# Performance work log

Measured on AMD Instinct MI355X. Metric: run time of the kernel, lower is better.

The kernel has to match this reference:

```python
import math
import jax, jax.numpy as jnp
from jax import lax
import numpy as np

D_MODEL = 1024
BATCH = 1
SEQ = 16384
DEPTH = 4
DEC_BATCH = 16
DEC_SEQ = 32
PAST_LEN = 1024

CHUNK = 64
N_EVEN = (DEPTH + 1) // 2
N_ODD = DEPTH // 2
H_A = 8
DA = 64
VA = 2 * DA
WA = H_A * VA
H_B = 8
DH_B = 128
WB = H_B * DH_B
D_RNN = 2 * D_MODEL
H_C = 16
BW = D_RNN // H_C
CONV_W = 4
C_RG = 8.0
QB = 128
EPS = 1e-6


def rmsnorm(x, w):
    xf = x.astype(jnp.float32)
    y = xf * lax.rsqrt(jnp.mean(xf * xf, axis=-1, keepdims=True) + EPS)
    return (y * w.astype(jnp.float32)).astype(x.dtype)


def adaln(x, c, norm_w, w_ada, b_ada):
    mod = jax.nn.silu(c) @ w_ada + b_ada
    shift, scale, gate = jnp.split(mod, 3, axis=-1)
    h = rmsnorm(x, norm_w) * (1 + scale[:, None, :]) + shift[:, None, :]
    return h, gate[:, None, :]


def diff_weights(s, lam):
    p = jax.nn.softmax(s, axis=-1)
    return p[:, :, 0] - lam * p[:, :, 1]


def diff_attn_prompt(q, k, v, lam):
    B, S = q.shape[:2]
    nq = S // QB
    key_chunk = jnp.arange(S) // CHUNK
    q_blocks = q.reshape(B, nq, QB, H_A, 2, DA).swapaxes(0, 1)
    starts = jnp.arange(nq) * QB

    def block(args):
        qb, start = args
        s = jnp.einsum('bqhcd,bkhcd->bhcqk', qb, k).astype(jnp.float32) * DA ** -0.5
        q_chunk = (start + jnp.arange(QB)) // CHUNK
        s = jnp.where(key_chunk[None, :] <= q_chunk[:, None], s, -jnp.inf)
        a = diff_weights(s, lam).astype(v.dtype)
        return jnp.einsum('bhqk,bkhe->bqhe', a, v)

    o = lax.map(block, (q_blocks, starts))
    return o.swapaxes(0, 1).reshape(B, S, H_A, VA)


def diff_attn_sample(q, k_all, v_all, lam):
    s = jnp.einsum('bqhcd,bkhcd->bhcqk', q, k_all).astype(jnp.float32) * DA ** -0.5
    a = diff_weights(s, lam).astype(v_all.dtype)
    return jnp.einsum('bhqk,bkhe->bqhe', a, v_all)


def mlstm_chunk(state, q, k, v, ig, lf):
    f32 = jnp.float32
    c0, n0, m0 = (t.astype(f32) for t in state)
    q, k, v = q.astype(f32), k.astype(f32), v.astype(f32)
    L = q.shape[1]
    b = jnp.cumsum(lf.astype(f32), axis=1).transpose(0, 2, 1)
    igt = ig.astype(f32).transpose(0, 2, 1)
    causal = jnp.tril(jnp.ones((L, L), dtype=bool))
    dmat = jnp.where(causal, b[..., :, None] - b[..., None, :] + igt[..., None, :], -jnp.inf)
    m_t = jnp.maximum(b + m0[..., None], jnp.max(dmat, axis=-1))
    w = jnp.exp(dmat - m_t[..., None])
    inter = jnp.exp(b + m0[..., None] - m_t)
    s = jnp.einsum('bthd,bshd->bhts', q, k) * w
    num = (jnp.einsum('bhts,bshe->bthe', s, v)
           + inter.transpose(0, 2, 1)[..., None] * jnp.einsum('bthd,bhde->bthe', q, c0))
    den = jnp.sum(s, axis=-1) + inter * jnp.einsum('bthd,bhd->bht', q, n0)
    denom = jnp.maximum(jnp.abs(den), jnp.exp(-m_t)).transpose(0, 2, 1)[..., None]
    h = num / denom
    b_last = b[..., -1]
    m_last = m_t[..., -1]
    ws = jnp.exp(b_last[..., None] - b + igt - m_last[..., None])
    decay = jnp.exp(b_last + m0 - m_last)
    c_new = decay[..., None, None] * c0 + jnp.einsum('bhs,bshd,bshe->bhde', ws, k, v)
    n_new = decay[..., None] * n0 + jnp.einsum('bhs,bshd->bhd', ws, k)
    return (c_new, n_new, m_last), h


def mlstm_prompt(q, k, v, ig, lf):
    B, S, H, Dh = q.shape
    nc = S // CHUNK

    def to_chunks(t):
        return t.reshape((B, nc, CHUNK) + t.shape[2:]).swapaxes(0, 1)

    init = (jnp.zeros((B, H, Dh, Dh), jnp.float32), jnp.zeros((B, H, Dh), jnp.float32),
            jnp.zeros((B, H), jnp.float32))

    def step(state, xs):
        return mlstm_chunk(state, *xs)

    state, h = lax.scan(step, init, (to_chunks(q), to_chunks(k), to_chunks(v), to_chunks(ig), to_chunks(lf)))
    return state, h.swapaxes(0, 1).reshape(B, S, H, Dh)


def causal_conv(xr, buf, w, b):
    T = xr.shape[1]
    xpad = jnp.concatenate([buf.astype(xr.dtype), xr], axis=1)
    y = sum(xpad[:, j:j + T] * w[j] for j in range(CONV_W)) + b
    return y, xpad[:, -(CONV_W - 1):]


def rglru(xc, wa, ba, wx, bx, lam, h0):
    f32 = jnp.float32
    B, T, _ = xc.shape
    xf = xc.astype(f32)
    xh = xf.reshape(B, T, H_C, BW)
    r = jax.nn.sigmoid(jnp.einsum('bthi,hij->bthj', xh, wa.astype(f32)).reshape(B, T, D_RNN) + ba.astype(f32))
    i = jax.nn.sigmoid(jnp.einsum('bthi,hij->bthj', xh, wx.astype(f32)).reshape(B, T, D_RNN) + bx.astype(f32))
    log_a = -C_RG * jax.nn.softplus(-lam.astype(f32)) * r
    a = jnp.exp(log_a)
    u = jnp.sqrt(-jnp.expm1(2.0 * log_a)) * (i * xf)
    u = u.at[:, 0].add(a[:, 0] * h0.astype(f32))
    _, hs = lax.associative_scan(lambda l, rr: (l[0] * rr[0], rr[0] * l[1] + rr[1]), (a, u), axis=1)
    return hs


def even_layer(h, li, e, p, cache):
    B, T, _ = h.shape
    sizes = (WA, WA, WA, WA, WB, WB, WB, WB, WB, H_B, H_B)
    proj = h @ p['w_in_even'][e]
    qa, ka, va, za, qb, kb, vb, ob, zb, ig, fg = jnp.split(proj, np.cumsum(sizes)[:-1].tolist(), axis=-1)
    qa = qa.reshape(B, T, H_A, 2, DA)
    ka = ka.reshape(B, T, H_A, 2, DA)
    va = va.reshape(B, T, H_A, VA)
    lam_init = 0.8 - 0.6 * math.exp(-0.3 * li)
    f32 = jnp.float32
    lam = (jnp.exp(jnp.sum(p['lambda_q1'][e].astype(f32) * p['lambda_k1'][e].astype(f32)))
           - jnp.exp(jnp.sum(p['lambda_q2'][e].astype(f32) * p['lambda_k2'][e].astype(f32))) + lam_init)
    if cache is None:
        oa = diff_attn_prompt(qa, ka, va, lam)
    else:
        k_past, v_past, c0, n0, m0 = cache
        oa = diff_attn_sample(qa, jnp.concatenate([k_past, ka], axis=1),
                              jnp.concatenate([v_past, va], axis=1), lam)
    oa = (rmsnorm(oa, p['subln_w'][e]) * (1.0 - lam_init)).reshape(B, T, WA) * jax.nn.silu(za)
    qb = qb.reshape(B, T, H_B, DH_B)
    kb = kb.reshape(B, T, H_B, DH_B) * DH_B ** -0.5
    vb = vb.reshape(B, T, H_B, DH_B)
    bg = p['b_gates_even'][e]
    ig = ig + bg[:H_B]
    lf = jax.nn.log_sigmoid((fg + bg[H_B:]).astype(f32))
    if cache is None:
        (c_new, n_new, m_new), hb = mlstm_prompt(qb, kb, vb, ig, lf)
    else:
        (c_new, n_new, m_new), hb = mlstm_chunk((c0, n0, m0), qb, kb, vb, ig, lf)
    hb = jax.nn.sigmoid(ob.astype(f32)).reshape(B, T, H_B, DH_B) * hb
    hb = rmsnorm(hb, p['mh_norm_w'][e].reshape(H_B, DH_B)).astype(h.dtype).reshape(B, T, WB)
    hb = hb * jax.nn.silu(zb)
    y = jnp.concatenate([oa, hb], axis=-1) @ p['w_out_even'][e]
    return y, (ka, va, c_new, n_new, m_new)


def odd_layer(h, o, p, cache):
    B, T, _ = h.shape
    xr, zr = jnp.split(h @ p['w_in_odd'][o], 2, axis=-1)
    if cache is None:
        buf = jnp.zeros((B, CONV_W - 1, D_RNN), h.dtype)
        h0 = jnp.zeros((B, D_RNN), jnp.float32)
    else:
        buf, h0 = cache
    xc, conv_state = causal_conv(xr, buf, p['conv_w'][o], p['conv_b'][o])
    hr = rglru(xc, p['rg_wa'][o], p['rg_ba'][o], p['rg_wx'][o], p['rg_bx'][o], p['rg_lambda'][o], h0)
    y = (hr.astype(h.dtype) * jax.nn.silu(zr)) @ p['w_out_odd'][o]
    return y, (conv_state, hr[:, -1])


def trunk(x, c, p, cache):
    even_states, odd_states = [], []
    for li in range(DEPTH):
        h, gate = adaln(x, c, p['norm_w'][li], p['w_ada'][li], p['b_ada'][li])
        if li % 2 == 0:
            e = li // 2
            lc = None if cache is None else (cache['k'][e], cache['v'][e], cache['c'][e], cache['n'][e], cache['m'][e])
            y, st = even_layer(h, li, e, p, lc)
            even_states.append(st)
        else:
            o = li // 2
            lc = None if cache is None else (cache['conv'][o], cache['h'][o])
            y, st = odd_layer(h, o, p, lc)
            odd_states.append(st)
        x = x + gate * y.astype(x.dtype)
    ev = [jnp.stack(s) for s in zip(*even_states)]
    od = [jnp.stack(s) for s in zip(*odd_states)]
    return rmsnorm(x, p['final_w']), ev, od


def setup_inputs(seed: int = 0) -> dict:
    key = jax.random.key(seed)
    ks = iter(jax.random.split(key, 48))
    D = D_MODEL

    def nrm(shape, s):
        return jax.random.normal(next(ks), shape, jnp.float32) * s

    u = jax.random.uniform(next(ks), (N_ODD, D_RNN), jnp.float32, 0.9, 0.999)
    sg = u ** (1.0 / C_RG)
    return {
        'x_prompt': nrm((BATCH, SEQ, D), 1.0),
        'x_sample': nrm((DEC_BATCH, DEC_SEQ, D), 1.0),
        'c_prompt': nrm((BATCH, D), 1.0),
        'c_sample': nrm((DEC_BATCH, D), 1.0),
        'cache_k': nrm((N_EVEN, DEC_BATCH, PAST_LEN, H_A, 2, DA), 1.0),
        'cache_v': nrm((N_EVEN, DEC_BATCH, PAST_LEN, H_A, VA), 1.0),
        'state_mlstm_c': nrm((N_EVEN, DEC_BATCH, H_B, DH_B, DH_B), 0.1),
        'state_mlstm_n': nrm((N_EVEN, DEC_BATCH, H_B, DH_B), 0.1),
        'state_mlstm_m': nrm((N_EVEN, DEC_BATCH, H_B), 0.5),
        'state_conv': nrm((N_ODD, DEC_BATCH, CONV_W - 1, D_RNN), 1.0),
        'state_rglru': nrm((N_ODD, DEC_BATCH, D_RNN), 0.5),
        'norm_w': 1.0 + nrm((DEPTH, D), 0.02),
        'w_ada': nrm((DEPTH, D, 3 * D), 0.5 * D ** -0.5),
        'b_ada': nrm((DEPTH, 3 * D), 0.01),
        'w_in_even': nrm((N_EVEN, D, 4 * WA + 5 * WB + 2 * H_B), D ** -0.5),
        'b_gates_even': jnp.concatenate([nrm((N_EVEN, H_B), 0.1),
                                         jnp.broadcast_to(jnp.linspace(3.0, 6.0, H_B), (N_EVEN, H_B)) + nrm((N_EVEN, H_B), 0.1)], axis=-1),
        'lambda_q1': nrm((N_EVEN, DA), 0.1),
        'lambda_k1': nrm((N_EVEN, DA), 0.1),
        'lambda_q2': nrm((N_EVEN, DA), 0.1),
        'lambda_k2': nrm((N_EVEN, DA), 0.1),
        'subln_w': 1.0 + nrm((N_EVEN, VA), 0.02),
        'mh_norm_w': 1.0 + nrm((N_EVEN, WB), 0.02),
        'w_out_even': nrm((N_EVEN, WA + WB, D), (WA + WB) ** -0.5),
        'w_in_odd': nrm((N_ODD, D, 2 * D_RNN), D ** -0.5),
        'conv_w': nrm((N_ODD, CONV_W, D_RNN), CONV_W ** -0.5),
        'conv_b': nrm((N_ODD, D_RNN), 0.01),
        'rg_wa': nrm((N_ODD, H_C, BW, BW), BW ** -0.5),
        'rg_ba': nrm((N_ODD, D_RNN), 0.01),
        'rg_wx': nrm((N_ODD, H_C, BW, BW), BW ** -0.5),
        'rg_bx': nrm((N_ODD, D_RNN), 0.01),
        'rg_lambda': jnp.log(sg) - jnp.log1p(-sg),
        'w_out_odd': nrm((N_ODD, D_RNN, D), D_RNN ** -0.5),
        'final_w': 1.0 + nrm((D,), 0.02),
    }


def reference(x_prompt, x_sample, c_prompt, c_sample, cache_k, cache_v, state_mlstm_c, state_mlstm_n,
              state_mlstm_m, state_conv, state_rglru, norm_w, w_ada, b_ada, w_in_even, b_gates_even,
              lambda_q1, lambda_k1, lambda_q2, lambda_k2, subln_w, mh_norm_w, w_out_even, w_in_odd,
              conv_w, conv_b, rg_wa, rg_ba, rg_wx, rg_bx, rg_lambda, w_out_odd, final_w):
    p = dict(norm_w=norm_w, w_ada=w_ada, b_ada=b_ada, w_in_even=w_in_even, b_gates_even=b_gates_even,
             lambda_q1=lambda_q1, lambda_k1=lambda_k1, lambda_q2=lambda_q2, lambda_k2=lambda_k2,
             subln_w=subln_w, mh_norm_w=mh_norm_w, w_out_even=w_out_even, w_in_odd=w_in_odd,
# ... rest of the reference not shown
```

## Files before the change

kernel.hip:

```cpp
#include <hip/hip_runtime.h>
#include <hip/hip_cooperative_groups.h>
#include <cstdio>
#include <cstring>
namespace cg = cooperative_groups;

#ifndef MEGA
#define MEGA 1
#endif
#ifndef PM
#define PM 0xffff
#endif
#ifndef REP
#define REP 0
#endif
#ifndef REPA
#define REPA 0
#endif

#define LAS __attribute__((address_space(3)))
typedef unsigned short u16;
typedef unsigned int u32;
using bf16x8 = __attribute__((ext_vector_type(8))) short;
using f32x4 = __attribute__((ext_vector_type(4))) float;
using u32x4 = __attribute__((ext_vector_type(4))) unsigned int;
// ... 266 lines not shown
  }
}

template <int EPI, int BM>
__device__ void gemm_phase(int wv, PRM p, char* smem, const u16* __restrict__ A, int lda,
                           const u16* __restrict__ Bt, int ldb, int K, int ntn, int li) {
  constexpr int MT = BM / 32;
  constexpr int NA = BM / 64;
  constexpr int STG = (BM + 128) * 64;
  constexpr int NM = NT / BM;
  const int tid = tid_opaque(wv), lane = tid & 63, w = tid >> 6;
  const int wr = w >> 1, wc = w & 1, l15 = lane & 15, q4 = lane >> 4;
  const int total = NM * ntn;
  const int nloc = gridDim.x >> 3;
  const int nk = K >> 5;
  const int gk = (0x1320 >> ((lane >> 4) * 4)) & 3;
  const int dsw = ((lane & 3) ^ gk) * 8;
  const int fk = (0x1320 >> ((l15 >> 2) * 4)) & 3;
  const int po = (q4 ^ fk) * 16;
  for (int it = 0;; ++it) {
    const int base = it * 8 * nloc;
    if (base >= total) break;
    const int Lidx = (it * 8 + (blockIdx.x & 7)) * nloc + (blockIdx.x >> 3);
    if (Lidx >= total) continue;
    const int g = Lidx / (8 * ntn), r = Lidx - g * 8 * ntn;
    const int gsz = min(8, NM - g * 8);
    const int tm = g * 8 + r % gsz, tn = r / gsz;
    const int m0 = tm * BM, n0 = tn * 128;
    f32x4 acc[MT][4];
#pragma unroll
    for (int m = 0; m < MT; ++m)
#pragma unroll
      for (int n = 0; n < 4; ++n) acc[m][n] = f32x4{0.f, 0.f, 0.f, 0.f};
    const u16* Ag = A + (size_t)(m0 + w * NA * 16 + (lane >> 2)) * lda + dsw;
    const u16* Bg = Bt + (size_t)(n0 + w * 32 + (lane >> 2)) * ldb + dsw;
#define G_DMA(KT, ST)                                                                              \
  {                                                                                                \
    _Pragma("unroll") for (int i = 0; i < NA; ++i)                                                 \
      __builtin_amdgcn_global_load_lds((const unsigned*)(Ag + (size_t)(i * 16) * lda + (KT) * 32), \
          (LAS unsigned*)(smem + (ST) * STG + (w * NA + i) * 1024 + lane * 16), 16, 0, 0);         \
    _Pragma("unroll") for (int i = 0; i < 2; ++i)                                                  \
      __builtin_amdgcn_global_load_lds((const unsigned*)(Bg + (size_t)(i * 16) * ldb + (KT) * 32),   \
          (LAS unsigned*)(smem + (ST) * STG + BM * 64 + (w * 2 + i) * 1024 + lane * 16), 16, 0, 0); \
  }
    asm volatile("s_waitcnt vmcnt(0)" ::: "memory");
    __syncthreads();
    constexpr int NS = (BM == 256) ? 3 : 4;
    G_DMA(0, 0)
    G_DMA(1, 1)
    if (NS == 4) { G_DMA(2, 2) }
    int st = 0;
    for (int kt = 0; kt < nk; ++kt) {
      const int rem = nk - 1 - kt;
      if (BM == 256) {
        if (rem >= 1) asm volatile("s_waitcnt vmcnt(6)" ::: "memory");
        else asm volatile("s_waitcnt vmcnt(0)" ::: "memory");
      } else {
        if (rem >= 2) asm volatile("s_waitcnt vmcnt(8)" ::: "memory");
        else if (rem == 1) asm volatile("s_waitcnt vmcnt(4)" ::: "memory");
        else asm volatile("s_waitcnt vmcnt(0)" ::: "memory");
      }
      __builtin_amdgcn_s_barrier();
      if (kt + NS - 1 < nk) {
        const int s2 = (st >= 1) ? st - 1 : NS - 1;
        G_DMA(kt + NS - 1, s2)
      }
      __builtin_amdgcn_sched_barrier(0);
      const char* cA = smem + st * STG + (wr * (BM / 2) + l15) * 64 + po;
      const char* cB = smem + st * STG + BM * 64 + (wc * 64 + l15) * 64 + po;
      bf16x8 af[MT], bfr[4];
      const unsigned aA = (unsigned)(size_t)(LAS const char*)cA, aB = (unsigned)(size_t)(LAS const char*)cB;
#pragma unroll
      for (int m = 0; m < MT; ++m)
        asm volatile("ds_read_b128 %0, %1 offset:%2" : "=v"(af[m]) : "v"(aA), "i"(m * 16 * 64));
#pragma unroll
      for (int n = 0; n < 4; ++n)
        asm volatile("ds_read_b128 %0, %1 offset:%2" : "=v"(bfr[n]) : "v"(aB), "i"(n * 16 * 64));
      if (MT == 8)
        asm volatile("s_waitcnt lgkmcnt(0)" : "+v"(af[0]), "+v"(af[1]), "+v"(af[2]), "+v"(af[3]), "+v"(af[MT - 4]), "+v"(af[MT - 3]),
                     "+v"(af[MT - 2]), "+v"(af[MT - 1]), "+v"(bfr[0]), "+v"(bfr[1]), "+v"(bfr[2]), "+v"(bfr[3]));
      else
        asm volatile("s_waitcnt lgkmcnt(0)" : "+v"(af[0]), "+v"(af[1]), "+v"(af[2]), "+v"(af[3]), "+v"(bfr[0]), "+v"(bfr[1]),
                     "+v"(bfr[2]), "+v"(bfr[3]));

#pragma unroll
      for (int m = 0; m < MT; ++m)
#pragma unroll
        for (int n = 0; n < 4; ++n) acc[m][n] = mfma16(af[m], bfr[n], acc[m][n]);

      st = (st == NS - 1) ? 0 : st + 1;
    }
#undef G_DMA
#pragma unroll
    for (int m = 0; m < MT; ++m)
#pragma unroll
      for (int n = 0; n < 4; ++n)
        gemm_store<EPI>(p, li, m0 + wr * (BM / 2) + m * 16 + q4 * 4, n0 + wc * 64 + n * 16 + l15, acc[m][n]);
  }
}

template <int NQT, bool SAMPLE>
__device__ void attn_item(int wv, PRM p, char* smem, int ei, int h, int idx, float lam, float lam_init) {
  const int tid = tid_opaque(wv), lane = tid & 63, w = tid >> 6;
  const int c = w & 1, qh = w >> 1, l15 = lane & 15, q4 = lane >> 4;
  u16* sK = (u16*)smem;
  u16* sV = sK + 64 * 136;
  const u16* Qg = p.PROJ;
  const u16* Kg = p.PROJ + (size_t)1 * NT * 1024;
  const u16* Vtg = p.PROJ + (size_t)2 * NT * 1024;
  const u16* Zg = p.PROJ + (size_t)3 * NT * 1024;
  constexpr int QW = NQT * 16;
  const int tokq0 = SAMPLE ? SP + idx * 32 : idx * 64;
  u16* sQ = sV + 128 * 72;
#pragma unroll
  for (int i = 0; i < NQT * 2; ++i) {
    const int id = tid + i * 256;
    *(u32x4*)(sQ + (id >> 4) * 136 + (id & 15) * 8) =
        *(const u32x4*)(Qg + (size_t)(tokq0 + (id >> 4)) * 1024 + h * 128 + (id & 15) * 8);
  }
  f32x4 o[8][NQT];
  float m_run[NQT], l_run[NQT];
#pragma unroll
  for (int qt = 0; qt < NQT; ++qt) {
    m_run[qt] = -1e30f; l_run[qt] = 0.f;
#pragma unroll
    for (int et = 0; et < 8; ++et) o[et][qt] = f32x4{0.f, 0.f, 0.f, 0.f};
  }
  const int nkt = SAMPLE ? 17 : idx + 1;
  const float SC = 0.125f * 1.4426950408889634f;
  u32x4 rk[4], rv[4];
  float4 fk[8], fv[8];
  if (SAMPLE) {
    const float* ck = p.in[4] + ((size_t)(ei * 16 + idx) * 1024) * 1024 + h * 128;
    const float* cv = p.in[5] + ((size_t)(ei * 16 + idx) * 1024) * 1024 + h * 128;
#pragma unroll
    for (int i = 0; i < 8; ++i) {
      const int id = tid + i * 256;
      fk[i] = *(const float4*)(ck + (size_t)(id >> 5) * 1024 + (id & 31) * 4);
      fv[i] = *(const float4*)(cv + (size_t)(id & 63) * 1024 + (id >> 6) * 4);
    }
  }
  if (!SAMPLE) {
#pragma unroll
    for (int i = 0; i < 4; ++i) {
      const int id = tid + i * 256;
      rk[i] = *(const u32x4*)(Kg + (size_t)(0 * 64 + (id >> 4)) * 1024 + h * 128 + (id & 15) * 8);
      rv[i] = *(const u32x4*)(Vtg + (size_t)(h * 128 + (id >> 3)) * NT + 0 * 64 + (id & 7) * 8);
    }
  }
  for (int kt = 0; kt < nkt; ++kt) {
    __syncthreads();
    int nmt = 4;
    if (!SAMPLE) {
#pragma unroll
      for (int i = 0; i < 4; ++i) {
        const int id = tid + i * 256;
        *(u32x4*)(sK + (id >> 4) * 136 + (id & 15) * 8) = rk[i];
        *(u32x4*)(sV + (id >> 3) * 72 + (id & 7) * 8) = rv[i];
      }
    } else {
      if (kt < 16) {
#pragma unroll
        for (int i = 0; i < 8; ++i) {
          const int id = tid + i * 256;
          const int key = id >> 5, c4 = id & 31;
          *(u32x2*)(sK + key * 136 + c4 * 4) = u32x2{pack2(fk[i].x, fk[i].y), pack2(fk[i].z, fk[i].w)};
        }
#pragma unroll
        for (int i = 0; i < 8; ++i) {
          const int id = tid + i * 256;
          const int key = id & 63, c4 = id >> 6;
          const int kp = (key >> 5) * 32 + ((key >> 2) & 3) * 8 + ((key >> 4) & 1) * 4 + (key & 3);
          sV[(c4 * 4 + 0) * 72 + kp] = f2bf(fv[i].x);
          sV[(c4 * 4 + 1) * 72 + kp] = f2bf(fv[i].y);
          sV[(c4 * 4 + 2) * 72 + kp] = f2bf(fv[i].z);
          sV[(c4 * 4 + 3) * 72 + kp] = f2bf(fv[i].w);
        }
      } else {
        nmt = 2;
        const int tk0 = SP + idx * 32;
#pragma unroll
        for (int i = 0; i < 2; ++i) {
          const int id = tid + i * 256;
          *(u32x4*)(sK + (id >> 4) * 136 + (id & 15) * 8) =
              *(const u32x4*)(Kg + (size_t)(tk0 + (id >> 4)) * 1024 + h * 128 + (id & 15) * 8);
          *(u32x4*)(sV + (id >> 2) * 72 + (id & 3) * 8) =
              *(const u32x4*)(Vtg + (size_t)(h * 128 + (id >> 2)) * NT + tk0 + (id & 3) * 8);
        }
      }
    }
    __syncthreads();
    if (!SAMPLE) {
      if (kt + 1 < nkt) {
#pragma unroll
        for (int i = 0; i < 4; ++i) {
          const int id = tid + i * 256;
          rk[i] = *(const u32x4*)(Kg + (size_t)((kt + 1) * 64 + (id >> 4)) * 1024 + h * 128 + (id & 15) * 8);
          rv[i] = *(const u32x4*)(Vtg + (size_t)(h * 128 + (id >> 3)) * NT + (kt + 1) * 64 + (id & 7) * 8);
        }
      }
    } else {
      if (kt + 1 < 16) {
        const float* ck = p.in[4] + ((size_t)(ei * 16 + idx) * 1024 + (kt + 1) * 64) * 1024 + h * 128;
        const float* cv = p.in[5] + ((size_t)(ei * 16 + idx) * 1024 + (kt + 1) * 64) * 1024 + h * 128;
#pragma unroll
        for (int i = 0; i < 8; ++i) {
          const int id = tid + i * 256;
          fk[i] = *(const float4*)(ck + (size_t)(id >> 5) * 1024 + (id & 31) * 4);
          fv[i] = *(const float4*)(cv + (size_t)(id & 63) * 1024 + (id >> 6) * 4);
        }
      }
    }
    __builtin_amdgcn_sched_barrier(0);
    f32x4 s[4][NQT];
    bf16x8 kf[4][2];
    bf16x8 qf[NQT][2];
#pragma unroll
    for (int qt = 0; qt < NQT; ++qt)
#pragma unroll
      for (int ks = 0; ks < 2; ++ks)
        qf[qt][ks] = *(const bf16x8*)(sQ + (qh * QW + qt * 16 + l15) * 136 + c * 64 + ks * 32 + q4 * 8);
#pragma unroll
    for (int mt = 0; mt < 4; ++mt)
#pragma unroll
      for (int ks = 0; ks < 2; ++ks)
        kf[mt][ks] = *(const bf16x8*)(sK + (mt * 16 + l15) * 136 + c * 64 + ks * 32 + q4 * 8);
    __builtin_amdgcn_sched_barrier(0);

#pragma unroll
    for (int mt = 0; mt < 4; ++mt)
#pragma unroll
      for (int qt = 0; qt < NQT; ++qt) {
        s[mt][qt] = f32x4{0.f, 0.f, 0.f, 0.f};
        if (mt < nmt) {
#pragma unroll
          for (int ks = 0; ks < 2; ++ks) s[mt][qt] = mfma16(kf[mt][ks], qf[qt][ks], s[mt][qt]);
        }
      }

    __builtin_amdgcn_sched_barrier(0);
    u32 pw[NQT][8];
#pragma unroll
    for (int qt = 0; qt < NQT; ++qt) {
      float mx = -1e30f;
#pragma unroll
      for (int mt = 0; mt < 4; ++mt)
        if (mt < nmt) {
#pragma unroll
          for (int j = 0; j < 4; ++j) mx = fmaxf(mx, s[mt][qt][j]);
        }
      mx = red16_max(mx) * SC;
      const float mnew = fmaxf(m_run[qt], mx);
      const float alpha = __builtin_amdgcn_exp2f(m_run[qt] - mnew);
      m_run[qt] = mnew;
      float psum = 0.f;
#pragma unroll
      for (int mt = 0; mt < 4; ++mt) {
#pragma unroll
        for (int j = 0; j < 4; ++j) {
          float pv = 0.f;
          if (mt < nmt) pv = __builtin_amdgcn_exp2f(s[mt][qt][j] * SC - mnew);
          psum += pv;
          s[mt][qt][j] = pv;
        }
        pw[qt][mt * 2 + 0] = pack2(s[mt][qt][0], s[mt][qt][1]);
        pw[qt][mt * 2 + 1] = pack2(s[mt][qt][2], s[mt][qt][3]);
      }
      l_run[qt] = l_run[qt] * alpha + psum;
      if (__builtin_amdgcn_ballot_w64(alpha != 1.f) != 0ull) {
#pragma unroll
        for (int et = 0; et < 8; ++et) o[et][qt] *= alpha;
      }
    }
    __builtin_amdgcn_sched_barrier(0);
    bf16x8 vf[8];
#pragma unroll
    for (int et = 0; et < 8; ++et) vf[et] = *(const bf16x8*)(sV + (et * 16 + l15) * 72 + q4 * 8);
    __builtin_amdgcn_sched_barrier(0);

#pragma unroll
    for (int et = 0; et < 8; ++et) {
      const bf16x8 a = vf[et];
#pragma unroll
      for (int qt = 0; qt < NQT; ++qt) {
        const bf16x8 b = mk8(pw[qt][0], pw[qt][1], pw[qt][2], pw[qt][3]);
        o[et][qt] = mfma16(a, b, o[et][qt]);
      }
    }

    __builtin_amdgcn_sched_barrier(0);
    if (nmt > 2) {
#pragma unroll
      for (int et = 0; et < 8; ++et) vf[et] = *(const bf16x8*)(sV + (et * 16 + l15) * 72 + 32 + q4 * 8);
      __builtin_amdgcn_sched_barrier(0);

#pragma unroll
      for (int et = 0; et < 8; ++et) {
        const bf16x8 a = vf[et];
#pragma unroll
        for (int qt = 0; qt < NQT; ++qt) {
          const bf16x8 b = mk8(pw[qt][4], pw[qt][5], pw[qt][6], pw[qt][7]);
          o[et][qt] = mfma16(a, b, o[et][qt]);
        }
      }

    }
  }
  float inv[NQT];
#pragma unroll
  for (int qt = 0; qt < NQT; ++qt) inv[qt] = rcpf_(red16_sum(l_run[qt]));
  float* exch = (float*)smem;
  __syncthreads();
  if (c == 1) {
#pragma unroll
    for (int qt = 0; qt < NQT; ++qt)
#pragma unroll
      for (int et = 0; et < 8; ++et)
#pragma unroll
        for (int j = 0; j < 4; ++j)
          exch[(qh * 128 + et * 16 + q4 * 4 + j) * QW + qt * 16 + l15] = o[et][qt][j] * inv[qt];
  }
  __syncthreads();
  if (c == 0) {
    const float* subw = p.in[20] + ei * 128;
#pragma unroll
    for (int qt = 0; qt < NQT; ++qt) {
      const int tok = tokq0 + qh * QW + qt * 16 + l15;
      float ss = 0.f;
#pragma unroll
      for (int et = 0; et < 8; ++et)
#pragma unroll
        for (int j = 0; j < 4; ++j) {
          const float v = o[et][qt][j] * inv[qt] -
                          lam * exch[(qh * 128 + et * 16 + q4 * 4 + j) * QW + qt * 16 + l15];
          o[et][qt][j] = v;
          ss += v * v;
        }
      ss = red16_sum(ss);
      const float rstd = rsqrtf(ss * (1.f / 128.f) + 1e-6f) * (1.f - lam_init);
#pragma unroll
      for (int et = 0; et < 8; ++et) {
        const int e0 = et * 16 + q4 * 4;
        const u32x2 zz = *(const u32x2*)(Zg + (size_t)tok * 1024 + h * 128 + e0);
        const float4 sw4 = *(const float4*)(subw + e0);
        const float r0 = o[et][qt][0] * rstd * sw4.x * siluf_(bflo(zz[0]));
        const float r1 = o[et][qt][1] * rstd * sw4.y * siluf_(bfhi(zz[0]));
        const float r2 = o[et][qt][2] * rstd * sw4.z * siluf_(bflo(zz[1]));
        const float r3 = o[et][qt][3] * rstd * sw4.w * siluf_(bfhi(zz[1]));
        *(u32x2*)(p.HC + (size_t)tok * PCC + h * 128 + e0) = u32x2{pack2(r0, r1), pack2(r2, r3)};
      }
    }
  }
  __syncthreads();
}

__device__ void attn_prompt_item(int wv, PRM p, char* smem, int ei, int h, int cq, float lam, float lam_init) {
  const int tid = tid_opaque(wv), lane = tid & 63, w = tid >> 6;
  const int c = w & 1, qh = w >> 1, l15 = lane & 15, q4 = lane >> 4;
  const u16* Qg = p.PROJ;
  const u16* Kg = p.PROJ + (size_t)1 * NT * 1024;
  const u16* Vtg = p.PROJ + (size_t)2 * NT * 1024;
  const u16* Zg = p.PROJ + (size_t)3 * NT * 1024;
  const int tokq0 = cq * 64;
  bf16x8 qf[2][2];
#pragma unroll
  for (int qt = 0; qt < 2; ++qt)
#pragma unroll
    for (int ks = 0; ks < 2; ++ks)
      qf[qt][ks] = *(const bf16x8*)(Qg + (size_t)(tokq0 + qh * 32 + qt * 16 + l15) * 1024 + h * 128 + c * 64 +
                                    ks * 32 + q4 * 8);
  f32x4 o[8][2];
  float m_run[2], l_run[2];
#pragma unroll
  for (int qt = 0; qt < 2; ++qt) {
    m_run[qt] = -1e30f; l_run[qt] = 0.f;
#pragma unroll
    for (int et = 0; et < 8; ++et) o[et][qt] = f32x4{0.f, 0.f, 0.f, 0.f};
  }
  const int nkt = cq + 1;
  const float SC = 0.125f * 1.4426950408889634f;
  const u16* Ksrc = Kg + (size_t)(w * 16 + (lane >> 4)) * 1024 + h * 128;
  const u16* Vsrc = Vtg + (size_t)(h * 128 + w * 32 + (lane >> 3)) * NT;
  const int vsw0 = ((lane & 7) ^ ((lane >> 4) & 7)) * 8, vsw1 = ((lane & 7) ^ ((4 + (lane >> 4)) & 7)) * 8;
#define A_DMA(KT, ST)                                                                                   \
  _Pragma("unroll") for (int i = 0; i < 4; ++i) {                                                       \
    const int ksw = ((lane & 15) ^ (i * 4 + (lane >> 4))) * 8;                                          \
    __builtin_amdgcn_global_load_lds((const unsigned*)(Ksrc + (size_t)((KT) * 64 + i * 4) * 1024 + ksw), \
        (LAS unsigned*)(smem + (ST) * 32768 + (w * 4 + i) * 1024 + lane * 16), 16, 0, 0);               \
    __builtin_amdgcn_global_load_lds((const unsigned*)(Vsrc + (size_t)(i * 8) * NT + (KT) * 64 + ((i & 1) ? vsw1 : vsw0)), \
        (LAS unsigned*)(smem + (ST) * 32768 + 16384 + (w * 4 + i) * 1024 + lane * 16), 16, 0, 0);       \
  }
  A_DMA(0, 0)
  const unsigned ldsb = (unsigned)(size_t)(LAS const char*)smem;
  const unsigned aK0 = ldsb + l15 * 256 + (((c * 8 + 0 * 4 + q4) ^ l15) * 16);
  const unsigned aK1 = ldsb + l15 * 256 + (((c * 8 + 1 * 4 + q4) ^ l15) * 16);
  const unsigned aV0 = ldsb + 16384 + l15 * 128 + (((0 * 4 + q4) ^ (l15 >> 1)) * 16);
  const unsigned aV1 = ldsb + 16384 + l15 * 128 + (((1 * 4 + q4) ^ (l15 >> 1)) * 16);
  for (int kt = 0; kt < nkt; ++kt) {
    const unsigned so = (kt & 1) * 32768;
    asm volatile("s_waitcnt vmcnt(0)" ::: "memory");
    __builtin_amdgcn_s_barrier();
    if (kt + 1 < nkt) { A_DMA(kt + 1, (kt + 1) & 1) }
    bf16x8 kf[4][2];
#pragma unroll
    for (int mt = 0; mt < 4; ++mt) {
      asm volatile("ds_read_b128 %0, %1 offset:%2" : "=v"(kf[mt][0]) : "v"(aK0 + so), "i"(mt * 4096));
      asm volatile("ds_read_b128 %0, %1 offset:%2" : "=v"(kf[mt][1]) : "v"(aK1 + so), "i"(mt * 4096));
    }
    asm volatile("s_waitcnt lgkmcnt(0)" : "+v"(kf[0][0]), "+v"(kf[0][1]), "+v"(kf[1][0]), "+v"(kf[1][1]), "+v"(kf[2][0]),
                 "+v"(kf[2][1]), "+v"(kf[3][0]), "+v"(kf[3][1]));
    f32x4 s[4][2];

#pragma unroll
    for (int mt = 0; mt < 4; ++mt)
#pragma unroll
      for (int qt = 0; qt < 2; ++qt) {
        s[mt][qt] = f32x4{0.f, 0.f, 0.f, 0.f};
#pragma unroll
        for (int ks = 0; ks < 2; ++ks) s[mt][qt] = mfma16(kf[mt][ks], qf[qt][ks], s[mt][qt]);
      }

    __builtin_amdgcn_sched_barrier(0);
    bf16x8 vf[8];
#pragma unroll
    for (int et = 0; et < 8; ++et)
      asm volatile("ds_read_b128 %0, %1 offset:%2" : "=v"(vf[et]) : "v"(aV0 + so), "i"(et * 2048));
    u32 pw[2][8];
#pragma unroll
    for (int qt = 0; qt < 2; ++qt) {
      float mx = -1e30f;
#pragma unroll
      for (int mt = 0; mt < 4; ++mt)
#pragma unroll
        for (int j = 0; j < 4; ++j) mx = fmaxf(mx, s[mt][qt][j]);
      mx = red16_max(mx) * SC;
      const float mnew = fmaxf(m_run[qt], mx);
      const float alpha = __builtin_amdgcn_exp2f(m_run[qt] - mnew);
      m_run[qt] = mnew;
      float psum = 0.f;
#pragma unroll
      for (int mt = 0; mt < 4; ++mt) {
#pragma unroll
        for (int j = 0; j < 4; ++j) {
          const float pv = __builtin_amdgcn_exp2f(s[mt][qt][j] * SC - mnew);
          psum += pv;
          s[mt][qt][j] = pv;
        }
        pw[qt][mt * 2 + 0] = pack2(s[mt][qt][0], s[mt][qt][1]);
        pw[qt][mt * 2 + 1] = pack2(s[mt][qt][2], s[mt][qt][3]);
      }
      l_run[qt] = l_run[qt] * alpha + psum;
      if (__builtin_amdgcn_ballot_w64(alpha != 1.f) != 0ull) {
#pragma unroll
        for (int et = 0; et < 8; ++et) o[et][qt] *= alpha;
      }
    }
    __builtin_amdgcn_sched_barrier(0);
#pragma unroll
    for (int ks2 = 0; ks2 < 2; ++ks2) {
      if (ks2 == 1) {
#pragma unroll
        for (int et = 0; et < 8; ++et)
          asm volatile("ds_read_b128 %0, %1 offset:%2" : "=v"(vf[et]) : "v"(aV1 + so), "i"(et * 2048));
      }
      asm volatile("s_waitcnt lgkmcnt(0)" : "+v"(vf[0]), "+v"(vf[1]), "+v"(vf[2]), "+v"(vf[3]), "+v"(vf[4]), "+v"(vf[5]),
                   "+v"(vf[6]), "+v"(vf[7]));

#pragma unroll
      for (int et = 0; et < 8; ++et)
#pragma unroll
        for (int qt = 0; qt < 2; ++qt) {
          const bf16x8 b = mk8(pw[qt][ks2 * 4 + 0], pw[qt][ks2 * 4 + 1], pw[qt][ks2 * 4 + 2], pw[qt][ks2 * 4 + 3]);
          o[et][qt] = mfma16(vf[et], b, o[et][qt]);
        }

      __builtin_amdgcn_sched_barrier(0);
    }
  }
#undef A_DMA
  float inv[2];
#pragma unroll
  for (int qt = 0; qt < 2; ++qt) inv[qt] = rcpf_(red16_sum(l_run[qt]));
  float* exch = (float*)smem;
  __syncthreads();
  if (c == 1) {
#pragma unroll
    for (int qt = 0; qt < 2; ++qt)
#pragma unroll
      for (int et = 0; et < 8; ++et)
#pragma unroll
        for (int j = 0; j < 4; ++j)
          exch[(qh * 128 + et * 16 + q4 * 4 + j) * 32 + qt * 16 + l15] = o[et][qt][j] * inv[qt];
  }
  __syncthreads();
  if (c == 0) {
    const float* subw = p.in[20] + ei * 128;
#pragma unroll
    for (int qt = 0; qt < 2; ++qt) {
      const int tok = tokq0 + qh * 32 + qt * 16 + l15;
      float ss = 0.f;
#pragma unroll
      for (int et = 0; et < 8; ++et)
#pragma unroll
        for (int j = 0; j < 4; ++j) {
          const float v = o[et][qt][j] * inv[qt] - lam * exch[(qh * 128 + et * 16 + q4 * 4 + j) * 32 + qt * 16 + l15];
          o[et][qt][j] = v;
          ss += v * v;
        }
      ss = red16_sum(ss);
      const float rstd = rsqrtf(ss * (1.f / 128.f) + 1e-6f) * (1.f - lam_init);
#pragma unroll
      for (int et = 0; et < 8; ++et) {
        const int e0 = et * 16 + q4 * 4;
        const u32x2 zz = *(const u32x2*)(Zg + (size_t)tok * 1024 + h * 128 + e0);
        const float4 sw4 = *(const float4*)(subw + e0);
        const float r0 = o[et][qt][0] * rstd * sw4.x * siluf_(bflo(zz[0]));
        const float r1 = o[et][qt][1] * rstd * sw4.y * siluf_(bfhi(zz[0]));
        const float r2 = o[et][qt][2] * rstd * sw4.z * siluf_(bflo(zz[1]));
        const float r3 = o[et][qt][3] * rstd * sw4.w * siluf_(bfhi(zz[1]));
        *(u32x2*)(p.HC + (size_t)tok * PCC + h * 128 + e0) = u32x2{pack2(r0, r1), pack2(r2, r3)};
      }
    }
  }
  __syncthreads();
}

template <int L>
__device__ __forceinline__ void mlstm_gates(PRM p, int ei, int h, int tok0, int lane, float& ig, float& b) {
  const float* bg = p.in[15] + ei * 16;
  ig = -1e30f;
  float lf = 0.f;
  if (lane < L) {
    const float* g = p.GATES + (size_t)(tok0 + lane) * 16;
    ig = g[h] + bg[h];
    const float f = g[8 + h] + bg[8 + h];
    lf = fminf(f, 0.f) - log1pf(__expf(-fabsf(f)));
  }
  b = lf;
#pragma unroll
  for (int d = 1; d < 64; d <<= 1) {
    const float t = __shfl_up(b, d);
    if (lane >= d) b += t;
  }
}

template <int L>
__device__ void m1_item(int wv, PRM p, char* smem, int ei, int slot, int h, int tok0) {
  const int tid = tid_opaque(wv), lane = tid & 63, w = tid >> 6, l15 = lane & 15, q4 = lane >> 4;
  u16* sKt = (u16*)smem;
  u16* sVt = sKt + 128 * 72;
  float* sws = (float*)(sVt + 128 * 72);
  if (w == 0) {
    float ig, b;
    mlstm_gates<L>(p, ei, h, tok0, lane, ig, b);
    const float blast = __shfl(b, L - 1);
    const float val = (lane < L) ? (blast - b + ig) : -1e30f;
    const float A = wave_max(val);
    if (lane < L) sws[lane] = __expf(val - A);
// ... 518 lines not shown
        const int chg = hc * 128 + w * 32 + nt * 16 + l15;
        *(float2*)(p.AGG + ((size_t)chunk * 2048 + chg) * 2) = make_float2(carryP[nt], carryH[nt]);
      }
    }
  }
#undef RG_LOAD
}

#define XB_TMO      128
#define XB_XCNT(j)  (256  + 64 * (j))
#define XB_XSUB(j)  (1280 + 64 * (j))
#define XB_XGEN(j)  (2304 + 64 * (j))
#define XB_TOP      3328
#define XB_TOPGEN   3392
#define XCD_BAR_WORDS 3456
#define XB_SPIN_CAP (1u << 18)
__device__ __forceinline__ unsigned xb_ld(unsigned* p)              { return __hip_atomic_load(p, __ATOMIC_RELAXED, __HIP_MEMORY_SCOPE_AGENT); }
__device__ __forceinline__ unsigned xb_add(unsigned* p, unsigned v) { return __hip_atomic_fetch_add(p, v, __ATOMIC_RELAXED, __HIP_MEMORY_SCOPE_AGENT); }
__device__ __forceinline__ unsigned xb_xcc_id() { return (unsigned)__builtin_amdgcn_s_getreg((3 << 11) | 20) & 0xFu; }
#define XB_SPIN(cond, bar) do { unsigned _sp = 0; while (cond) { __builtin_amdgcn_s_sleep(1); \
    if ((++_sp & 255u) == 0u) { if (xb_ld(&(bar)[XB_TMO])) break; if (_sp > XB_SPIN_CAP) { atomicAdd(&(bar)[XB_TMO], 1u); break; } } } } while (0)
struct XcdBarrier { unsigned* bar; unsigned x; volatile LAS unsigned* st; };
__device__ __forceinline__ XcdBarrier xcd_barrier_post(unsigned* bar, volatile LAS unsigned* st) {
    XcdBarrier b; b.bar = bar; b.x = xb_xcc_id(); b.st = st;
    if (threadIdx.x == 0) (void)xb_add(&bar[XB_XCNT(b.x)], 1u);
    return b;
}
__device__ __forceinline__ void xcd_barrier_complete(unsigned* bar, unsigned x, unsigned& nloc, unsigned& nx) {
    const unsigned G = gridDim.x * gridDim.y * gridDim.z;
    unsigned sum, cnt, mine, sp = 0u;
    for (;;) {
        sum = 0u; cnt = 0u; mine = 0u;
#pragma unroll
        for (unsigned j = 0; j < 16; ++j) { const unsigned c = xb_ld(&bar[XB_XCNT(j)]); sum += c; cnt += (c > 0u) ? 1u : 0u; mine = (j == x) ? c : mine; }
        if (sum == G) break;
        __builtin_amdgcn_s_sleep(1);
        if ((++sp & 255u) == 0u) { if (xb_ld(&bar[XB_TMO])) break; if (sp > XB_SPIN_CAP) { atomicAdd(&bar[XB_TMO], 1u); break; } }
    }
    nloc = mine > 0u ? mine : 1u; nx = cnt > 0u ? cnt : 1u;
}
__device__ __forceinline__ void xcd_barrier(const XcdBarrier& b, bool leader) {
    asm volatile("s_waitcnt vmcnt(0)" ::: "memory");
    __syncthreads();
    if (leader) {
        unsigned* bar = b.bar;
        __builtin_amdgcn_s_waitcnt(0);
        unsigned nloc = b.st[0], nx = b.st[1];
        if (nloc == 0u) { xcd_barrier_complete(bar, b.x, nloc, nx); b.st[0] = nloc; b.st[1] = nx; }
        const unsigned old = xb_add(&bar[XB_XSUB(b.x)], 1u);
        const unsigned gen = old / nloc;
        if (old + 1u == (gen + 1u) * nloc) {
            __builtin_amdgcn_fence(__ATOMIC_RELEASE, "agent");
            asm volatile("s_waitcnt vmcnt(0)" ::: "memory");
            const unsigned og = xb_add(&bar[XB_TOP], 1u);
            const unsigned tg = og / nx;
            if (og + 1u == (tg + 1u) * nx) xb_add(&bar[XB_TOPGEN], 1u);
            else XB_SPIN(xb_ld(&bar[XB_TOPGEN]) == tg, bar);
            __builtin_amdgcn_fence(__ATOMIC_ACQUIRE, "agent");
            xb_add(&bar[XB_XGEN(b.x)], 1u);
            asm volatile("s_waitcnt vmcnt(0)" ::: "memory");
        } else {
            XB_SPIN(xb_ld(&bar[XB_XGEN(b.x)]) == gen, bar);
            __builtin_amdgcn_fence(__ATOMIC_ACQUIRE, "agent");
            asm volatile("s_waitcnt vmcnt(0)" ::: "memory");
        }
    }
    __syncthreads();
}

__device__ __forceinline__ int snake(int r, int G, int b) { return (r & 1) ? (r * G + (G - 1 - b)) : (r * G + b); }
__device__ __forceinline__ PRMP launder(PRMP q) { asm volatile("" : "+s"(q)); return q; }

__device__ void attn_phase(int wv, PRMP pp, char* smem, int li) {
  const int G = gridDim.x, bid = blockIdx.x, ei = li >> 1;
  const float lam_init = 0.8f - 0.6f * expf(-0.3f * (float)li);
  float lam;
  {
    PRM p = *launder(pp);
    const int lane = tid_opaque(wv) & 63;
    const float s1 = wave_sum(p.in[16][ei * 64 + lane] * p.in[17][ei * 64 + lane]);
    const float s2 = wave_sum(p.in[18][ei * 64 + lane] * p.in[19][ei * 64 + lane]);
    lam = expf(s1) - expf(s2) + lam_init;
  }
  const int hx = bid & 7, lb = bid >> 3, nlb = G >> 3;
  for (int rr = 0; rr < ((REPA & 1) ? 2 : 1); ++rr) {
    PRM p = *launder(pp);
    for (int it = lb; it < 16; it += nlb) attn_item<1, true>(wv, p, smem, ei, hx, it, lam, lam_init);
  }
  for (int rr = 0; rr < ((REPA & 2) ? 2 : 1); ++rr) {
    PRM p = *launder(pp);
    for (int r = 0; r * nlb < 256; ++r) {
      const int k = snake(r, nlb, lb);
      if (k < 256) attn_prompt_item(wv, p, smem, ei, hx, 255 - k, lam, lam_init);
    }
  }
  for (int rr = 0; rr < ((REPA & 4) ? 2 : 1); ++rr) {
    PRM p = *launder(pp);
    for (int k = bid; k < 2048; k += G) m1_item<64>(wv, p, smem, ei, k >> 3, k & 7, (k >> 3) * 64);
  }
  if (PM & 64) {
    PRM p = *launder(pp);
    for (int k2 = G - 1 - bid; k2 < 128; k2 += G) m1_item<32>(wv, p, smem, ei, 256 + (k2 >> 3), k2 & 7, SP + (k2 >> 3) * 32);
  }
}

__device__ void run_phase(int wv, PRMP pp, char* smem, int ph) {
  const int G = gridDim.x, bid = blockIdx.x;
  if (ph == 0) { if (PM & 1) prologue_phase(wv, *launder(pp), smem); return; }
  if (ph == 25) { if (PM & 2) norm_phase(wv, *launder(pp), 4); return; }
  const int li = (ph - 1) / 6, sub = (ph - 1) % 6;
  const bool even = (li & 1) == 0;
  const int ei = li >> 1, o = li >> 1;
  if (sub == 0) { if (PM & 2) norm_phase(wv, *launder(pp), li); return; }
  if (sub == 1) {
    if (!(PM & 4)) return;
    PRM p = *launder(pp);
    if (even) gemm_phase<EPI_INEVEN, 256>(wv, p, smem, p.HC, 1024, p.Wie[ei], 1024, 1024, 73, li);
    else gemm_phase<EPI_INODD, 256>(wv, p, smem, p.HC, 1024, p.Wio[o], 1024, 1024, 32, li);
    return;
  }
  if (sub == 5) {
    PRM p = *launder(pp);
    if (PM & 8) gemm_phase<EPI_OUT, 128>(wv, p, smem, p.HC, PCC, even ? p.Woe[ei] : p.Woo[o], PWO, 2048, 8, li);
    return;
  }
  if (even) {
    if (sub == 2) {
      attn_phase(wv, pp, smem, li);
    } else if (sub == 3) {
      if (PM & 128) m2_phase(wv, *launder(pp), ei);
    } else {
      if (PM & 256) {
        { PRM p = *launder(pp);
          for (int it = bid; it < 2048; it += G) m3_item<64>(wv, p, smem, ei, it >> 3, it & 7, (it >> 3) * 64); }
        { PRM p = *launder(pp);
          for (int k2 = G - 1 - bid; k2 < 128; k2 += G) m3_item<32>(wv, p, smem, ei, 256 + (k2 >> 3), k2 & 7, SP + (k2 >> 3) * 32); }
      }
    }
  } else {
    if (sub == 2) {
      PRM p = *launder(pp);
      if (PM & 512) for (int it = bid; it < 63 * 16; it += G)
        rg_item<64, false, false>(wv, p, smem, o, it & 15, (it >> 4) * 256, 4, 0, it >> 4, 0);
    } else if (sub == 3) {
      if (PM & 1024) {
        { PRM p = *launder(pp);
          for (int it = bid; it < 1024; it += G) rg_item<64, true, false>(wv, p, smem, o, it & 15, (it >> 4) * 256, 4, 0, it >> 4, 0); }
        { PRM p = *launder(pp);
          for (int k = G - 1 - bid; k < 256; k += G) rg_item<32, true, true>(wv, p, smem, o, k & 15, SP + (k >> 4) * 32, 1, SP + (k >> 4) * 32, 0, k >> 4); }
      }
    }
  }
}

__device__ __forceinline__ bool phase_is_nop(int ph) {
  if (ph == 0 || ph == 25) return false;
  const int li = (ph - 1) / 6, sub = (ph - 1) % 6;
  return (li & 1) && sub == 4;
}

__global__ void __launch_bounds__(NTHR, 2) fwd_kernel(Params p_unused, int ph_begin, int ph_end) {
  __shared__ __attribute__((aligned(16))) char smem[SMEM_BYTES];
  __shared__ uint4 xb_words;
  PRMP pp = (PRMP)__builtin_amdgcn_kernarg_segment_ptr();
  const int wv = __builtin_amdgcn_readfirstlane((int)(threadIdx.x >> 6));
  if (threadIdx.x == 0) xb_words = make_uint4(0u, 0u, 0u, 0u);
  __syncthreads();
  if (ph_end - ph_begin > 1) (void)xcd_barrier_post(launder(pp)->BAR, (volatile LAS unsigned*)&xb_words);
  int nsync = 0;
  for (int ph2 = ph_begin * 2; ph2 < ph_end * 2; ++ph2) {
    const int ph = ph2 >> 1;
    if (phase_is_nop(ph)) continue;
    if (ph2 & 1) {
      if (!REP) continue;
      const int li = (ph - 1) / 6, sub = (ph - 1) % 6;
      int bit = 0;
      if (ph == 0) bit = 1;
      else if (ph == 25) bit = 0;
      else if (sub == 0) bit = 2;
      else if (sub == 1) bit = 4;
      else if (sub == 2) bit = (li & 1) ? 512 : 0x70;
      else if (sub == 3) bit = (li & 1) ? 1024 : 0;
      else if (sub == 4) bit = 256;
      else if (sub == 5 && li == 0) bit = 0x800;
      if (!(REP & bit)) continue;
    }
    if (ph2 != ph_begin * 2) {
      if (ph_begin < 0) cg::this_grid().sync();
      {
        XcdBarrier xb;
        xb.bar = launder(pp)->BAR; xb.x = xb_xcc_id(); xb.st = (volatile LAS unsigned*)&xb_words;
        xcd_barrier(xb, wv == 0 && __lane_id() == 0);
      }
      ++nsync;
    }
    run_phase(wv, pp, smem, ph);
  }
}

extern "C" void kernel_launch(void* const* d_in, const int* in_sizes, int n_in, void* d_out, int out_size,
                              void* d_ws, size_t ws_size, hipStream_t stream) {
  Params p;
  memset(&p, 0, sizeof(p));
  for (int i = 0; i < 33; ++i) p.in[i] = (const float*)d_in[i];
  float* o = (float*)d_out;
  size_t off = 0;
  p.y = o; off += (size_t)NT * 1024;
  p.kp = o + off; off += (size_t)2 * SP * 1024;
  p.vp = o + off; off += (size_t)2 * SP * 1024;
  p.mcp = o + off; off += (size_t)2 * 8 * 16384;
  p.mnp = o + off; off += 2 * 8 * 128;
  p.mmp = o + off; off += 2 * 8;
  p.convp = o + off; off += 2 * 3 * 2048;
  p.rgp = o + off; off += 2 * 2048;
  p.ks = o + off; off += (size_t)2 * 512 * 1024;
  p.vs = o + off; off += (size_t)2 * 512 * 1024;
  p.mcs = o + off; off += (size_t)2 * 16 * 8 * 16384;
  p.mns = o + off; off += 2 * 16 * 8 * 128;
  p.mms = o + off; off += 2 * 16 * 8;
  p.convs = o + off; off += 2 * 16 * 3 * 2048;
  p.rgs = o + off; off += 2 * 16 * 2048;

  char* ws = (char*)d_ws;
  size_t wo = 0;
  auto take = [&](size_t bytes) { char* r = ws + wo; wo += (bytes + 255) & ~(size_t)255; return r; };
  p.HC = (u16*)take((size_t)NT * PCC * 2);
  p.PROJ = (u16*)take((size_t)NT * 9216 * 2);
  p.UST = (u16*)take((size_t)NSLOT * 8 * 16384 * 2);
  for (int e = 0; e < 2; ++e) p.Wie[e] = (u16*)take((size_t)9344 * 1024 * 2);
  for (int e = 0; e < 2; ++e) p.Woe[e] = (u16*)take((size_t)1024 * PWO * 2);
  for (int e = 0; e < 2; ++e) p.Wio[e] = (u16*)take((size_t)4096 * 1024 * 2);
  for (int e = 0; e < 2; ++e) p.Woo[e] = (u16*)take((size_t)1024 * PWO * 2);
  for (int e = 0; e < 2; ++e) p.Wra[e] = (u16*)take((size_t)16 * 128 * 128 * 2);
  for (int e = 0; e < 2; ++e) p.Wrx[e] = (u16*)take((size_t)16 * 128 * 128 * 2);
  p.MODS = (float*)take((size_t)4 * 17 * 3072 * 4);
  p.GATES = (float*)take((size_t)NT * 16 * 4);
  p.AB = (float*)take((size_t)NSLOT * 8 * 2 * 4);
  p.NST = (float*)take((size_t)NSLOT * 8 * 128 * 4);
  p.MST = (float*)take((size_t)NSLOT * 8 * 4);
  p.AGG = (float*)take((size_t)64 * 2048 * 2 * 4);
  p.BAR = (unsigned*)take((size_t)XCD_BAR_WORDS * 4);
  if (wo > ws_size) { fprintf(stderr, "workspace too small: need %zu have %zu\n", wo, ws_size); return; }

  int ti = 0, tstart = 0;
  auto addt = [&](const float* src, u16* dst, int K, int N, int Npad, int nb, int ldd) {
    TDesc& d = p.td[ti++];
    d.src = src; d.dst = dst; d.K = K; d.N = N; d.Npad = Npad; d.nb = nb; d.tstart = tstart; d.ldd = ldd;
    d.per = (K / 64) * (Npad / 64);
    tstart += d.per * nb;
  };
  for (int e = 0; e < 2; ++e) addt(p.in[14] + (size_t)e * 1024 * 9232, p.Wie[e], 1024, 9232, 9344, 1, 1024);
  for (int e = 0; e < 2; ++e) addt(p.in[22] + (size_t)e * 2048 * 1024, p.Woe[e], 2048, 1024, 1024, 1, PWO);
  for (int e = 0; e < 2; ++e) addt(p.in[23] + (size_t)e * 1024 * 4096, p.Wio[e], 1024, 4096, 4096, 1, 1024);
  for (int e = 0; e < 2; ++e) addt(p.in[31] + (size_t)e * 2048 * 1024, p.Woo[e], 2048, 1024, 1024, 1, PWO);
  for (int e = 0; e < 2; ++e) addt(p.in[26] + (size_t)e * 16 * 16384, p.Wra[e], 128, 128, 128, 16, 128);
  for (int e = 0; e < 2; ++e) addt(p.in[28] + (size_t)e * 16 * 16384, p.Wrx[e], 128, 128, 128, 16, 128);
  p.ntr = tstart;

  static int grid_blocks = 0;
  if (!grid_blocks) {
    int dev = 0, cus = 0, per_cu = 0;
    hipGetDevice(&dev);
    hipDeviceGetAttribute(&cus, hipDeviceAttributeMultiprocessorCount, dev);
    hipOccupancyMaxActiveBlocksPerMultiprocessor(&per_cu, fwd_kernel, NTHR, 0);
    if (per_cu > 2) per_cu = 2;
    if (per_cu < 1) per_cu = 1;
    grid_blocks = cus * per_cu;
  }
#if MEGA
  hipMemsetAsync(p.BAR, 0, (size_t)XCD_BAR_WORDS * 4, stream);
  int b = 0, e = 26;
  void* args[] = {&p, &b, &e};
  hipError_t err = hipLaunchCooperativeKernel((void*)fwd_kernel, dim3(grid_blocks), dim3(NTHR), args, 0, stream);
  if (err != hipSuccess) fprintf(stderr, "cooperative launch failed: %s (grid %d)\n", hipGetErrorString(err), grid_blocks);
#else
  for (int ph = 0; ph < 26; ++ph) {
    bool nop = false;
    if (ph != 0 && ph != 25) { int li = (ph - 1) / 6, sub = (ph - 1) % 6; nop = (li & 1) && sub == 4; }
    if (nop) continue;
    fwd_kernel<<<grid_blocks, NTHR, 0, stream>>>(p, ph, ph + 1);
  }
#endif
}
```

Baseline: 5.776 ms.

## Use atomic work queues for attention phase items and raise MFMA wave priority

Result: faster. 5.630 ms (-2.5%).

```diff
diff --git a/kernel.hip b/kernel.hip
--- a/kernel.hip
+++ b/kernel.hip
@@ -372,12 +372,12 @@
       else
         asm volatile("s_waitcnt lgkmcnt(0)" : "+v"(af[0]), "+v"(af[1]), "+v"(af[2]), "+v"(af[3]), "+v"(bfr[0]), "+v"(bfr[1]),
                      "+v"(bfr[2]), "+v"(bfr[3]));
-
+      __builtin_amdgcn_s_setprio(1);
 #pragma unroll
       for (int m = 0; m < MT; ++m)
 #pragma unroll
         for (int n = 0; n < 4; ++n) acc[m][n] = mfma16(af[m], bfr[n], acc[m][n]);
-
+      __builtin_amdgcn_s_setprio(0);
       st = (st == NS - 1) ? 0 : st + 1;
     }
 #undef G_DMA
@@ -516,7 +516,7 @@
       for (int ks = 0; ks < 2; ++ks)
         kf[mt][ks] = *(const bf16x8*)(sK + (mt * 16 + l15) * 136 + c * 64 + ks * 32 + q4 * 8);
     __builtin_amdgcn_sched_barrier(0);
-
+    __builtin_amdgcn_s_setprio(1);
 #pragma unroll
     for (int mt = 0; mt < 4; ++mt)
 #pragma unroll
@@ -527,7 +527,7 @@
           for (int ks = 0; ks < 2; ++ks) s[mt][qt] = mfma16(kf[mt][ks], qf[qt][ks], s[mt][qt]);
         }
       }
-
+    __builtin_amdgcn_s_setprio(0);
     __builtin_amdgcn_sched_barrier(0);
     u32 pw[NQT][8];
 #pragma unroll
@@ -567,7 +567,7 @@
 #pragma unroll
     for (int et = 0; et < 8; ++et) vf[et] = *(const bf16x8*)(sV + (et * 16 + l15) * 72 + q4 * 8);
     __builtin_amdgcn_sched_barrier(0);
-
+    __builtin_amdgcn_s_setprio(1);
 #pragma unroll
     for (int et = 0; et < 8; ++et) {
       const bf16x8 a = vf[et];
@@ -577,13 +577,13 @@
         o[et][qt] = mfma16(a, b, o[et][qt]);
       }
     }
-
+    __builtin_amdgcn_s_setprio(0);
     __builtin_amdgcn_sched_barrier(0);
     if (nmt > 2) {
 #pragma unroll
       for (int et = 0; et < 8; ++et) vf[et] = *(const bf16x8*)(sV + (et * 16 + l15) * 72 + 32 + q4 * 8);
       __builtin_amdgcn_sched_barrier(0);
-
+      __builtin_amdgcn_s_setprio(1);
 #pragma unroll
       for (int et = 0; et < 8; ++et) {
         const bf16x8 a = vf[et];
@@ -593,7 +593,7 @@
           o[et][qt] = mfma16(a, b, o[et][qt]);
         }
       }
-
+      __builtin_amdgcn_s_setprio(0);
     }
   }
   float inv[NQT];
@@ -700,7 +700,7 @@
     asm volatile("s_waitcnt lgkmcnt(0)" : "+v"(kf[0][0]), "+v"(kf[0][1]), "+v"(kf[1][0]), "+v"(kf[1][1]), "+v"(kf[2][0]),
                  "+v"(kf[2][1]), "+v"(kf[3][0]), "+v"(kf[3][1]));
     f32x4 s[4][2];
-
+    __builtin_amdgcn_s_setprio(1);
 #pragma unroll
     for (int mt = 0; mt < 4; ++mt)
 #pragma unroll
@@ -709,7 +709,7 @@
 #pragma unroll
         for (int ks = 0; ks < 2; ++ks) s[mt][qt] = mfma16(kf[mt][ks], qf[qt][ks], s[mt][qt]);
       }
-
+    __builtin_amdgcn_s_setprio(0);
     __builtin_amdgcn_sched_barrier(0);
     bf16x8 vf[8];
 #pragma unroll
@@ -755,7 +755,7 @@
       }
       asm volatile("s_waitcnt lgkmcnt(0)" : "+v"(vf[0]), "+v"(vf[1]), "+v"(vf[2]), "+v"(vf[3]), "+v"(vf[4]), "+v"(vf[5]),
                    "+v"(vf[6]), "+v"(vf[7]));
-
+      __builtin_amdgcn_s_setprio(1);
 #pragma unroll
       for (int et = 0; et < 8; ++et)
 #pragma unroll
@@ -763,7 +763,7 @@
           const bf16x8 b = mk8(pw[qt][ks2 * 4 + 0], pw[qt][ks2 * 4 + 1], pw[qt][ks2 * 4 + 2], pw[qt][ks2 * 4 + 3]);
           o[et][qt] = mfma16(vf[et], b, o[et][qt]);
         }
-
+      __builtin_amdgcn_s_setprio(0);
       __builtin_amdgcn_sched_barrier(0);
     }
   }
@@ -1448,26 +1448,50 @@
     const float s2 = wave_sum(p.in[18][ei * 64 + lane] * p.in[19][ei * 64 + lane]);
     lam = expf(s1) - expf(s2) + lam_init;
   }
-  const int hx = bid & 7, lb = bid >> 3, nlb = G >> 3;
-  for (int rr = 0; rr < ((REPA & 1) ? 2 : 1); ++rr) {
+  const int hx = bid & 7;
+  __shared__ int s_q;
+  unsigned* qw = launder(pp)->BAR + XCD_BAR_WORDS + (ei * 4) * 8 * 64 + hx * 64;
+  const bool leader = tid_opaque(wv) == 0;
+#define Q_PULL(QI, DST)                                                     \
+  {                                                                         \
+    if (leader) s_q = (int)xb_add(qw + (QI) * 8 * 64, 1u);                  \
+    __syncthreads();                                                        \
+    DST = s_q;                                                              \
+    __syncthreads();                                                        \
+  }
+  {
     PRM p = *launder(pp);
-    for (int it = lb; it < 16; it += nlb) attn_item<1, true>(wv, p, smem, ei, hx, it, lam, lam_init);
-  }
-  for (int rr = 0; rr < ((REPA & 2) ? 2 : 1); ++rr) {
+    for (;;) {
+      int it; Q_PULL(0, it)
+      if (it >= 16) break;
+      attn_item<1, true>(wv, p, smem, ei, hx, it, lam, lam_init);
+    }
+  }
+  {
     PRM p = *launder(pp);
-    for (int r = 0; r * nlb < 256; ++r) {
-      const int k = snake(r, nlb, lb);
-      if (k < 256) attn_prompt_item(wv, p, smem, ei, hx, 255 - k, lam, lam_init);
-    }
-  }
-  for (int rr = 0; rr < ((REPA & 4) ? 2 : 1); ++rr) {
+    for (;;) {
+      int k; Q_PULL(1, k)
+      if (k >= 256) break;
+      attn_prompt_item(wv, p, smem, ei, hx, 255 - k, lam, lam_init);
+    }
+  }
+  {
     PRM p = *launder(pp);
-    for (int k = bid; k < 2048; k += G) m1_item<64>(wv, p, smem, ei, k >> 3, k & 7, (k >> 3) * 64);
-  }
-  if (PM & 64) {
+    for (;;) {
+      int k; Q_PULL(2, k)
+      if (k >= 256) break;
+      m1_item<64>(wv, p, smem, ei, k, hx, k * 64);
+    }
+  }
+  {
     PRM p = *launder(pp);
-    for (int k2 = G - 1 - bid; k2 < 128; k2 += G) m1_item<32>(wv, p, smem, ei, 256 + (k2 >> 3), k2 & 7, SP + (k2 >> 3) * 32);
-  }
+    for (;;) {
+      int k; Q_PULL(3, k)
+      if (k >= 16) break;
+      m1_item<32>(wv, p, smem, ei, 256 + k, hx, SP + k * 32);
+    }
+  }
+#undef Q_PULL
 }
 
 __device__ void run_phase(int wv, PRMP pp, char* smem, int ph) {
@@ -1605,7 +1629,7 @@
   p.NST = (float*)take((size_t)NSLOT * 8 * 128 * 4);
   p.MST = (float*)take((size_t)NSLOT * 8 * 4);
   p.AGG = (float*)take((size_t)64 * 2048 * 2 * 4);
-  p.BAR = (unsigned*)take((size_t)XCD_BAR_WORDS * 4);
+  p.BAR = (unsigned*)take((size_t)(XCD_BAR_WORDS + 2 * 4 * 8 * 64) * 4);
   if (wo > ws_size) { fprintf(stderr, "workspace too small: need %zu have %zu\n", wo, ws_size); return; }
 
   int ti = 0, tstart = 0;
@@ -1634,7 +1658,7 @@
     grid_blocks = cus * per_cu;
   }
 #if MEGA
-  hipMemsetAsync(p.BAR, 0, (size_t)XCD_BAR_WORDS * 4, stream);
+  hipMemsetAsync(p.BAR, 0, (size_t)(XCD_BAR_WORDS + 2 * 4 * 8 * 64) * 4, stream);
   int b = 0, e = 26;
   void* args[] = {&p, &b, &e};
   hipError_t err = hipLaunchCooperativeKernel((void*)fwd_kernel, dim3(grid_blocks), dim3(NTHR), args, 0, stream);
```
